# Kernel tuning notes

Hardware: AMD Instinct MI355X
Metric: run time of the kernel (lower is better)

Reference implementation:

```python
"""One inference step of a hybrid streaming encoder trunk (DEPTH layers), two request groups sharing all weights.

Layer (pre-RMSNorm, plain residual adds):
  x += 1/2 * SwiGLU_1(RMSNorm(x))
  h  = RMSNorm(x);  z = h @ w_in  (one combined input projection, columns split among head groups)
     head group A (4 heads x 128): HGRN2 gated linear recurrence with state expansion, chunkwise form
     head group B (4 heads x 128): causal chunked spatial gating unit (gMLP), 128-position chunks
  x += concat(o_A, o_B) @ w_out   (one output projection)
  x += 1/2 * SwiGLU_2(RMSNorm(x))
final RMSNorm.

Inputs:
  x_prompt   (BATCH, SEQ, D_MODEL)          first SEQ frames of BATCH new streams, positions 0..SEQ-1
  x_sample   (DEC_BATCH, DEC_SEQ, D_MODEL)   next frames of running streams, positions PAST_LEN..PAST_LEN+DEC_SEQ-1
  state_hgrn (DEPTH, DEC_BATCH, N_HGRN_HEADS, HGRN_HEAD_DIM, HGRN_HEAD_DIM)  carried HGRN2 matrix state
  weights (see setup_inputs)
Outputs (tuple):
  y_prompt            (BATCH, SEQ, D_MODEL)
  y_sample            (DEC_BATCH, DEC_SEQ, D_MODEL)
  state_hgrn_prompt   (DEPTH, BATCH, N_HGRN_HEADS, HGRN_HEAD_DIM, HGRN_HEAD_DIM)     final HGRN2 state of the prompt streams
  state_hgrn_sample   (DEPTH, DEC_BATCH, N_HGRN_HEADS, HGRN_HEAD_DIM, HGRN_HEAD_DIM) updated HGRN2 state of the sample streams
  state_sgu_v_sample  (DEPTH, DEC_BATCH, DEC_SEQ, D_SGU)  normalised v rows of the new (partial) 128-position chunk
"""
import jax, jax.numpy as jnp
from jax import lax

D_MODEL = 1024
BATCH = 32
SEQ = 2048
DEPTH = 4
DEC_BATCH = 32
DEC_SEQ = 64

CHUNK = 64
D_MIX = D_MODEL
D_HGRN = D_MIX // 2
N_HGRN_HEADS = 4
HGRN_HEAD_DIM = D_HGRN // N_HGRN_HEADS
D_SGU = D_MIX - D_HGRN
N_SGU_HEADS = 4
SGU_HEAD_DIM = D_SGU // N_SGU_HEADS
SGU_CHUNK = 128
D_FF = 2816
FFN_RESIDUAL_WEIGHT = 0.5
D_IN = 4 * D_HGRN + 2 * D_SGU
EPS = 1e-6


def rms_norm(x, g):
    x32 = x.astype(jnp.float32)
    y = x32 * lax.rsqrt(jnp.mean(x32 * x32, axis=-1, keepdims=True) + EPS)
    return (y * g.astype(jnp.float32)).astype(x.dtype)


def swiglu(x, w1, w3, w2):
    return (jax.nn.silu(x @ w1) * (x @ w3)) @ w2


def layer_lower_bounds(lb_logits):
    p = jax.nn.softmax(lb_logits.astype(jnp.float32), axis=0)
    return jnp.cumsum(p, axis=0) - p[0:1]


def gla_block_step(S, blk):
    q, k, v, logf = blk
    c = q.shape[2]
    b = jnp.cumsum(logf, axis=2)
    o_inter = jnp.einsum('bhtk,bhkv->bhtv', q * jnp.exp(b), S)
    mask = jnp.tril(jnp.ones((c, c), dtype=bool))[:, :, None]
    diff = b[:, :, :, None, :] - b[:, :, None, :, :]
    decay = jnp.exp(jnp.where(mask, diff, -jnp.inf))
    att = jnp.einsum('bhtk,bhtsk,bhsk->bhts', q, decay, k)
    o = o_inter + jnp.einsum('bhts,bhsv->bhtv', att, v)
    b_last = b[:, :, -1, :]
    S_new = jnp.exp(b_last)[..., None] * S + jnp.einsum(
        'bhsk,bhsv->bhkv', k * jnp.exp(b_last[:, :, None, :] - b), v)
    return S_new, o


def hgrn2_mixer(zq, zf, zi, zg, lb, out_gain, S0):
    B, L, _ = zq.shape
    H, Dh = N_HGRN_HEADS, HGRN_HEAD_DIM
    heads = lambda t: t.astype(jnp.float32).reshape(B, L, H, Dh)
    q = jax.nn.silu(heads(zq)) * (Dh ** -0.5)
    f = lb.reshape(H, Dh) + (1.0 - lb.reshape(H, Dh)) * jax.nn.sigmoid(heads(zf))
    logf = jnp.log(f)
    k = 1.0 - f
    v = heads(zi)
    c = min(L, CHUNK)
    n = L // c
    to_blocks = lambda t: t.reshape(B, n, c, H, Dh).transpose(1, 0, 3, 2, 4)
    S_fin, o = lax.scan(gla_block_step, S0, (to_blocks(q), to_blocks(k), to_blocks(v), to_blocks(logf)))
    o = o.transpose(1, 0, 3, 2, 4).reshape(B, L, H, Dh)
    o = o * lax.rsqrt(jnp.mean(o * o, axis=-1, keepdims=True) + EPS) * out_gain.astype(jnp.float32).reshape(H, Dh)
    o = o * jax.nn.silu(heads(zg))
    return o.reshape(B, L, D_HGRN).astype(zq.dtype), S_fin


def sgu_mixer(zu, zv, ln_g, ln_b, w_s, b_s):
    B, L, _ = zu.shape
    Hs, Ch = N_SGU_HEADS, SGU_HEAD_DIM
    c = min(L, SGU_CHUNK)
    n = L // c
    u = jax.nn.gelu(zu).reshape(B, L, Hs, Ch)
    v = jax.nn.gelu(zv).astype(jnp.float32).reshape(B, L, Hs, Ch)
    mu = jnp.mean(v, axis=-1, keepdims=True)
    var = jnp.mean(jnp.square(v - mu), axis=-1, keepdims=True)
    vn = (v - mu) * lax.rsqrt(var + EPS) * ln_g.astype(jnp.float32).reshape(Hs, Ch) \
        + ln_b.astype(jnp.float32).reshape(Hs, Ch)
    vn = vn.astype(zu.dtype)
    ws = jnp.tril(w_s[:, :c, :c])
    mixed = jnp.einsum('hts,bnshd->bnthd', ws, vn.reshape(B, n, c, Hs, Ch)) \
        + b_s[:, :c].T[None, None, :, :, None]
    out = u * mixed.reshape(B, L, Hs, Ch)
    return out.reshape(B, L, D_SGU), vn.reshape(B, L, D_SGU)


def trunk(x, S0_stack, lbs, norm_ffn1, ffn1_w1, ffn1_w3, ffn1_w2, norm_mix, w_in, hgrn_out_norm,
          sgu_ln_g, sgu_ln_b, sgu_w_s, sgu_b_s, w_out, norm_ffn2, ffn2_w1, ffn2_w3, ffn2_w2, final_norm):
    states, vrows = [], []
    cuts = [D_HGRN, 2 * D_HGRN, 3 * D_HGRN, 4 * D_HGRN, 4 * D_HGRN + D_SGU]
    for l in range(DEPTH):
        x = x + FFN_RESIDUAL_WEIGHT * swiglu(rms_norm(x, norm_ffn1[l]), ffn1_w1[l], ffn1_w3[l], ffn1_w2[l])
        h = rms_norm(x, norm_mix[l])
        zq, zf, zi, zg, zu, zv = jnp.split(h @ w_in[l], cuts, axis=-1)
        o_a, S = hgrn2_mixer(zq, zf, zi, zg, lbs[l], hgrn_out_norm[l], S0_stack[l].astype(jnp.float32))
        o_b, vn = sgu_mixer(zu, zv, sgu_ln_g[l], sgu_ln_b[l], sgu_w_s[l], sgu_b_s[l])
        x = x + jnp.concatenate([o_a, o_b.astype(o_a.dtype)], axis=-1) @ w_out[l]
        x = x + FFN_RESIDUAL_WEIGHT * swiglu(rms_norm(x, norm_ffn2[l]), ffn2_w1[l], ffn2_w3[l], ffn2_w2[l])
        states.append(S)
        vrows.append(vn)
    return rms_norm(x, final_norm), jnp.stack(states), jnp.stack(vrows)


def setup_inputs(seed: int = 0) -> dict:
    key = jax.random.key(seed)
    ks = jax.random.split(key, 24)
    f32 = jnp.float32
    nrm = lambda k, shape, s: jax.random.normal(k, shape, f32) * s
    gain = lambda k, shape: 1.0 + 0.02 * jax.random.normal(k, shape, f32)
    return {
        "x_prompt": nrm(ks[0], (BATCH, SEQ, D_MODEL), 1.0),
        "x_sample": nrm(ks[1], (DEC_BATCH, DEC_SEQ, D_MODEL), 1.0),
        "state_hgrn": nrm(ks[2], (DEPTH, DEC_BATCH, N_HGRN_HEADS, HGRN_HEAD_DIM, HGRN_HEAD_DIM), 0.5),
        "lb_logits": nrm(ks[3], (DEPTH, D_HGRN), 1.0),
        "norm_ffn1": gain(ks[4], (DEPTH, D_MODEL)),
        "ffn1_w1": nrm(ks[5], (DEPTH, D_MODEL, D_FF), D_MODEL ** -0.5),
        "ffn1_w3": nrm(ks[6], (DEPTH, D_MODEL, D_FF), D_MODEL ** -0.5),
        "ffn1_w2": nrm(ks[7], (DEPTH, D_FF, D_MODEL), D_FF ** -0.5),
        "norm_mix": gain(ks[8], (DEPTH, D_MODEL)),
        "w_in": nrm(ks[9], (DEPTH, D_MODEL, D_IN), D_MODEL ** -0.5),
        "hgrn_out_norm": gain(ks[10], (DEPTH, D_HGRN)),
        "sgu_ln_g": gain(ks[11], (DEPTH, D_SGU)),
        "sgu_ln_b": nrm(ks[12], (DEPTH, D_SGU), 0.02),
        "sgu_w_s": nrm(ks[13], (DEPTH, N_SGU_HEADS, SGU_CHUNK, SGU_CHUNK), SGU_CHUNK ** -0.5),
        "sgu_b_s": gain(ks[14], (DEPTH, N_SGU_HEADS, SGU_CHUNK)),
        "w_out": nrm(ks[15], (DEPTH, D_MIX, D_MODEL), D_MIX ** -0.5),
        "norm_ffn2": gain(ks[16], (DEPTH, D_MODEL)),
        "ffn2_w1": nrm(ks[17], (DEPTH, D_MODEL, D_FF), D_MODEL ** -0.5),
        "ffn2_w3": nrm(ks[18], (DEPTH, D_MODEL, D_FF), D_MODEL ** -0.5),
        "ffn2_w2": nrm(ks[19], (DEPTH, D_FF, D_MODEL), D_FF ** -0.5),
        "final_norm": gain(ks[20], (D_MODEL,)),
    }


def reference(x_prompt, x_sample, state_hgrn, lb_logits, norm_ffn1, ffn1_w1, ffn1_w3, ffn1_w2, norm_mix,
              w_in, hgrn_out_norm, sgu_ln_g, sgu_ln_b, sgu_w_s, sgu_b_s, w_out, norm_ffn2, ffn2_w1,
              ffn2_w3, ffn2_w2, final_norm):
    lbs = layer_lower_bounds(lb_logits)
    weights = (norm_ffn1, ffn1_w1, ffn1_w3, ffn1_w2, norm_mix, w_in, hgrn_out_norm, sgu_ln_g, sgu_ln_b,
               sgu_w_s, sgu_b_s, w_out, norm_ffn2, ffn2_w1, ffn2_w3, ffn2_w2, final_norm)
    zeros = jnp.zeros((DEPTH, x_prompt.shape[0], N_HGRN_HEADS, HGRN_HEAD_DIM, HGRN_HEAD_DIM), jnp.float32)
    y_prompt, s_prompt, _ = trunk(x_prompt, zeros, lbs, *weights)
    y_sample, s_sample, v_sample = trunk(x_sample, state_hgrn, lbs, *weights)
    state_hgrn_prompt = s_prompt.astype(x_prompt.dtype)
    state_hgrn_sample = s_sample.astype(state_hgrn.dtype)
    state_sgu_v_sample = v_sample.astype(x_sample.dtype)
    return (y_prompt, y_sample, state_hgrn_prompt, state_hgrn_sample, state_sgu_v_sample)
```

## Files before the change

### kernel.hip

```cpp
#include <hip/hip_runtime.h>
#include <hip/hip_cooperative_groups.h>
#include <cstdio>
#include <cstdint>
namespace cg = cooperative_groups;
namespace pg8 {
#define PG8_LAS __attribute__((address_space(3)))
typedef unsigned short bf16_t;
typedef short bf16x8 __attribute__((ext_vector_type(8)));
typedef float f32x4 __attribute__((ext_vector_type(4)));
typedef unsigned u32x4 __attribute__((ext_vector_type(4)));
constexpr int BM = 256, BK = 64, HALF = 128, HTB = HALF * BK * 2  , STAGE_BYTES = 8 * HTB, NXCD = 8, WGM = 8;

__host__ __device__ __forceinline__ int lds_byte(int r, int c) { const int st = (r >> 4) * 2 + (c >> 5), rr = r & 15, cc = c & 31, ob = rr * 64 + cc * 2; return st * 1024 + (ob ^ (((ob >> 9) & 1) << 5)); }
__host__ __device__ __forceinline__ void stage_rc(int b, int& R, int& C) { const int st = b / 1024, sb = b % 1024, swz = sb ^ (((sb >> 9) & 1) << 5); R = (st >> 1) * 16 + swz / 64; C = (st & 1) * 32 + (swz % 64) / 2; }
__host__ __device__ __forceinline__ int perm32(int rho) { const int n = rho >> 4, i = rho & 15; return 8 * (i >> 2) + 4 * n + (i & 3); }

struct Unit { int pm, pn; };
struct Gemm { const bf16_t* A; const bf16_t* Bt; int M, N, K; };

struct StaticOrder {
    int nM, nN, nwg, G, c;
    __host__ __device__ void init(int M, int N, int G_, int c_) { nM = M / BM; nN = N / BM; nwg = nM * nN; G = G_; c = c_; }
    __host__ __device__ bool next(int i, Unit& u) const {
        const long L = (long)i * G + c; if (L >= nwg) return false;
// ... 228 lines not shown
constexpr size_t WS_XG = ((WS_W + NL * SZ_WLAYER + 4095) / 4096) * 4096;
constexpr size_t WS_Z = WS_XG + (size_t)MROWS * DM * 2;
constexpr size_t WS_O = WS_Z + (size_t)MROWS * DIN * 2;
constexpr size_t WS_SSQ = WS_O + (size_t)MROWS * DM * 2;
constexpr size_t WS_CTR = WS_SSQ + (size_t)13 * MROWS * 16 * 4;
constexpr size_t WS_BAR = WS_CTR + 4096;
constexpr size_t WS_END = WS_BAR + 16384;
constexpr size_t OUT_STP = (size_t)MROWS * DM, OUT_STS = OUT_STP + (size_t)NL * 32 * 4 * 128 * 128, OUT_VS = OUT_STS + (size_t)NL * 32 * 4 * 128 * 128;

struct Params {
    const float *x_prompt, *x_sample, *state_in, *lb_logits, *norm_ffn1, *f1w1, *f1w3, *f1w2, *norm_mix, *w_in, *hgrn_gain, *sgu_g, *sgu_b, *sgu_w, *sgu_bs, *w_out, *norm_ffn2, *f2w1, *f2w3, *f2w2, *final_norm;
    float* out; unsigned char* ws;
};

__device__ __forceinline__ float bf2f(bf16 v) { return __uint_as_float(((unsigned)v) << 16); }
__device__ __forceinline__ unsigned f2bf(float f) { unsigned u = __float_as_uint(f); return (u + 0x7fffu + ((u >> 16) & 1u)) >> 16; }
__device__ __forceinline__ unsigned pk2(float lo, float hi) { return pg8::cvt_pk_bf16(lo, hi); }
__device__ __forceinline__ float lo_f(unsigned w) { return __uint_as_float(w << 16); }
__device__ __forceinline__ float hi_f(unsigned w) { return __uint_as_float(w & 0xffff0000u); }
__device__ __forceinline__ float silu_f(float x) { return x / (1.0f + __expf(-x)); }
__device__ __forceinline__ float gelu_f(float x) { const float u = 1.5957691216f * (x + 0.044715f * x * x * x); return x / (1.0f + __expf(-u)); }
__device__ __forceinline__ float wave_sum(float v) {
#pragma unroll
    for (int o = 1; o < 64; o <<= 1) v += __shfl_xor(v, o);
    return v;
}
#define LDS_WAIT() asm volatile("s_waitcnt lgkmcnt(0)" ::: "memory")
#define MFMA16(a, b, c) __builtin_amdgcn_mfma_f32_16x16x32_bf16((a), (b), (c), 0, 0, 0)

#define XB_TMO      128
#define XB_XCNT(j)  (256  + 64 * (j))
#define XB_XSUB(j)  (1280 + 64 * (j))
#define XB_XGEN(j)  (2304 + 64 * (j))
#define XB_TOP      3328
#define XB_TOPGEN   3392
#define XCD_BAR_WORDS 3456
#define XB_SPIN_CAP (1u << 18)

__device__ __forceinline__ unsigned xb_ld(unsigned* p)              { return __hip_atomic_load(p, __ATOMIC_RELAXED, __HIP_MEMORY_SCOPE_AGENT); }
__device__ __forceinline__ unsigned xb_add(unsigned* p, unsigned v) { return __hip_atomic_fetch_add(p, v, __ATOMIC_RELAXED, __HIP_MEMORY_SCOPE_AGENT); }
__device__ __forceinline__ unsigned xb_xcc_id() { return (unsigned)__builtin_amdgcn_s_getreg((3 << 11) | 20) & 0xFu; }
#define XB_SPIN(cond, bar) do { unsigned _sp = 0; while (cond) { __builtin_amdgcn_s_sleep(1); \
    if ((++_sp & 255u) == 0u) { if (xb_ld(&(bar)[XB_TMO])) break; if (_sp > XB_SPIN_CAP) { atomicAdd(&(bar)[XB_TMO], 1u); break; } } } } while (0)

struct XcdBarrier {
    unsigned* bar; unsigned x;
    volatile LAS unsigned* st;
};

__device__ __forceinline__ XcdBarrier xcd_barrier_post(unsigned* bar, volatile LAS unsigned* st) {
    XcdBarrier b; b.bar = bar; b.x = xb_xcc_id(); b.st = st;
    if (threadIdx.x == 0) (void)xb_add(&bar[XB_XCNT(b.x)], 1u);
    return b;
}
__device__ __forceinline__ void xcd_barrier_complete(unsigned* bar, unsigned x, unsigned& nloc, unsigned& nx) {
    const unsigned G = gridDim.x * gridDim.y * gridDim.z;
    unsigned sum, cnt, mine, sp = 0u;
    for (;;) {
        sum = 0u; cnt = 0u; mine = 0u;
#pragma unroll
        for (unsigned j = 0; j < 16; ++j) { const unsigned c = xb_ld(&bar[XB_XCNT(j)]); sum += c; cnt += (c > 0u) ? 1u : 0u; mine = (j == x) ? c : mine; }
        if (sum == G) break;
        __builtin_amdgcn_s_sleep(1);
        if ((++sp & 255u) == 0u) { if (xb_ld(&bar[XB_TMO])) break; if (sp > XB_SPIN_CAP) { atomicAdd(&bar[XB_TMO], 1u); break; } }
    }
    nloc = mine > 0u ? mine : 1u; nx = cnt > 0u ? cnt : 1u;
}

__device__ __forceinline__ void xcd_barrier(const XcdBarrier& b) {
    asm volatile("s_waitcnt vmcnt(0)" ::: "memory");
    __syncthreads();
    if (threadIdx.x == 0) {
        unsigned* bar = b.bar;
        __builtin_amdgcn_s_waitcnt(0);
        unsigned nloc = b.st[0], nx = b.st[1];
        if (nloc == 0u) { xcd_barrier_complete(bar, b.x, nloc, nx); b.st[0] = nloc; b.st[1] = nx; }
        const unsigned old = xb_add(&bar[XB_XSUB(b.x)], 1u);
        const unsigned gen = old / nloc;
        if (old + 1u == (gen + 1u) * nloc) {
            __builtin_amdgcn_fence(__ATOMIC_RELEASE, "agent");
            asm volatile("s_waitcnt vmcnt(0)" ::: "memory");
            const unsigned og = xb_add(&bar[XB_TOP], 1u);
            const unsigned tg = og / nx;
            if (og + 1u == (tg + 1u) * nx) xb_add(&bar[XB_TOPGEN], 1u);
            else XB_SPIN(xb_ld(&bar[XB_TOPGEN]) == tg, bar);
            __builtin_amdgcn_fence(__ATOMIC_ACQUIRE, "agent");
            xb_add(&bar[XB_XGEN(b.x)], 1u);
            asm volatile("s_waitcnt vmcnt(0)" ::: "memory");
        } else {
            XB_SPIN(xb_ld(&bar[XB_XGEN(b.x)]) == gen, bar);
            __builtin_amdgcn_fence(__ATOMIC_ACQUIRE, "agent");
            asm volatile("s_waitcnt vmcnt(0)" ::: "memory");
        }
    }
    __syncthreads();
}

__device__ __forceinline__ void tr_item(const float* W, int K, int N, bf16* WT, int k0, int n0, int drow0, LAS float* scr, int lane) {
#pragma unroll 8
    for (int i = 0; i < 32; ++i) { const int kk = 2 * i + (lane >> 5); scr[kk * 33 + (lane & 31)] = W[(size_t)(k0 + kk) * N + n0 + (lane & 31)]; }
    LDS_WAIT();
    const int c = lane & 7;
#pragma unroll
    for (int j = 0; j < 4; ++j) { const int n = (lane >> 3) + 8 * j; const LAS float* s = scr + (8 * c) * 33 + n;
        u32x4 o; o.x = pk2(s[0 * 33], s[1 * 33]); o.y = pk2(s[2 * 33], s[3 * 33]); o.z = pk2(s[4 * 33], s[5 * 33]); o.w = pk2(s[6 * 33], s[7 * 33]);
        *(u32x4*)(WT + (size_t)(drow0 + n) * K + k0 + 8 * c) = o; }
    LDS_WAIT();
}
__device__ __forceinline__ void prologue(LAS unsigned char* lds, const Params& p) {
    int tid_ = threadIdx.x; asm volatile("" : "+v"(tid_)); const int tid = tid_, lane = tid & 63, wave = tid >> 6;
    const int gw = blockIdx.x * NWAVES + wave, NGW = gridDim.x * NWAVES;
    LAS float* scr = (LAS float*)(lds + wave * 16384);
    constexpr int I_UP = (DM / 64) * (DFF / 32), I_DN = (DFF / 64) * (DM / 32), I_IN = (DM / 64) * (DIN / 32), I_OUT = (DM / 64) * (DM / 32);
    constexpr int I_LAYER = 6 * I_UP + I_IN + I_OUT;
    static_assert(I_UP == I_DN, "item counts");
    for (int it = gw; it < NL * I_LAYER; it += NGW) {
        const int l = it / I_LAYER; int r = it % I_LAYER;
        bf16* wl = (bf16*)(p.ws + WS_W + (size_t)l * SZ_WLAYER);
        const size_t oup = (size_t)l * DM * DFF, oin = (size_t)l * DM * DIN, oout = (size_t)l * DM * DM;
        if (r < 2 * I_UP) {
            const int w3 = r >= I_UP; r -= w3 * I_UP; const int kb = r / (DFF / 32), nb = r % (DFF / 32), n0 = 32 * nb;
            tr_item((w3 ? p.f1w3 : p.f1w1) + oup, DM, DFF, (bf16*)((unsigned char*)wl + OFF_W13A), 64 * kb, n0, (n0 >> 7) * 256 + (n0 & 127) + w3 * 128 - 0, scr, lane); continue; }
        r -= 2 * I_UP;
        if (r < I_DN) { const int kb = r / (DM / 32), nb = r % (DM / 32); tr_item(p.f1w2 + oup, DFF, DM, (bf16*)((unsigned char*)wl + OFF_W2A), 64 * kb, 32 * nb, 32 * nb, scr, lane); continue; }
        r -= I_DN;
        if (r < I_IN) { const int kb = r / (DIN / 32), nb = r % (DIN / 32); tr_item(p.w_in + oin, DM, DIN, (bf16*)((unsigned char*)wl + OFF_WIN), 64 * kb, 32 * nb, 32 * nb, scr, lane); continue; }
        r -= I_IN;
        if (r < I_OUT) { const int kb = r / (DM / 32), nb = r % (DM / 32); tr_item(p.w_out + oout, DM, DM, (bf16*)((unsigned char*)wl + OFF_WOUT), 64 * kb, 32 * nb, 32 * nb, scr, lane); continue; }
        r -= I_OUT;
        if (r < 2 * I_UP) {
            const int w3 = r >= I_UP; r -= w3 * I_UP; const int kb = r / (DFF / 32), nb = r % (DFF / 32), n0 = 32 * nb;
            tr_item((w3 ? p.f2w3 : p.f2w1) + oup, DM, DFF, (bf16*)((unsigned char*)wl + OFF_W13B), 64 * kb, n0, (n0 >> 7) * 256 + (n0 & 127) + w3 * 128, scr, lane); continue; }
        r -= 2 * I_UP;
        { const int kb = r / (DM / 32), nb = r % (DM / 32); tr_item(p.f2w2 + oup, DFF, DM, (bf16*)((unsigned char*)wl + OFF_W2B), 64 * kb, 32 * nb, 32 * nb, scr, lane); }
    }
    float* X = p.out; bf16* XG = (bf16*)(p.ws + WS_XG); float* ssq = (float*)(p.ws + WS_SSQ);
    for (int m = gw; m < MROWS; m += NGW) {
        const float* src = m < MP ? p.x_prompt + (size_t)m * DM : p.x_sample + (size_t)(m - MP) * DM;
        float ss = 0.f;
#pragma unroll
        for (int j = 0; j < 4; ++j) {
            const f32x4 v = ((const f32x4*)src)[lane + 64 * j]; const f32x4 g = ((const f32x4*)p.norm_ffn1)[lane + 64 * j];
            ss += (v[0] * v[0] + v[1] * v[1]) + (v[2] * v[2] + v[3] * v[3]);
            ((f32x4*)(X + (size_t)m * DM))[lane + 64 * j] = v;
            u32x2 w; w.x = pk2(v[0] * g[0], v[1] * g[1]); w.y = pk2(v[2] * g[2], v[3] * g[3]);
            ((u32x2*)(XG + (size_t)m * DM))[lane + 64 * j] = w;
        }
        ss = wave_sum(ss);
        if (lane < 16) ssq[(size_t)m * 16 + lane] = lane == 0 ? ss : 0.f;
    }
    if (blockIdx.x == 0) { if (tid < 64) ((unsigned*)(p.ws + WS_CTR))[tid] = 0u; for (int i = tid; i < XCD_BAR_WORDS; i += NTHREADS) ((unsigned*)(p.ws + WS_BAR))[i] = 0u; }
}

constexpr int H_QA = 0, H_KA = 17408, H_OF = 0, H_KAT = 34816, H_VT = 53248, H_P = 71680, H_ST = 80896, H_SEG = 115712, H_EREF = 117760, H_DEC = 118272, H_SC = 118784;
constexpr int PQ = 136, PT = 72, POF = 132;
__device__ __forceinline__ void hgrn_seq(LAS unsigned char* lds, const Params& p, int l, int b, int h, bool samp) {
    int tid_ = threadIdx.x; asm volatile("" : "+v"(tid_)); const int tid = tid_, lane = tid & 63, w = tid >> 6, fr = lane & 15, fq = lane >> 4;
    const int c = tid & 127, seg = tid >> 7;
    LAS bf16* QA = (LAS bf16*)(lds + H_QA); LAS bf16* KA = (LAS bf16*)(lds + H_KA); LAS bf16* KAT = (LAS bf16*)(lds + H_KAT); LAS bf16* VT = (LAS bf16*)(lds + H_VT);
    LAS bf16* PP = (LAS bf16*)(lds + H_P); LAS bf16* ST = (LAS bf16*)(lds + H_ST); LAS float* OF = (LAS float*)(lds + H_OF);
    LAS float* SEG = (LAS float*)(lds + H_SEG); LAS float* EREF = (LAS float*)(lds + H_EREF); LAS float* DEC = (LAS float*)(lds + H_DEC); LAS float* SC = (LAS float*)(lds + H_SC);
    const bf16* Z = (const bf16*)(p.ws + WS_Z); bf16* O = (bf16*)(p.ws + WS_O);
    float lbv;
    { const float* lg = p.lb_logits + h * 128 + c; const float a0 = lg[0], a1 = lg[512], a2 = lg[1024], a3 = lg[1536];
      const float mx = fmaxf(fmaxf(a0, a1), fmaxf(a2, a3)); const float e0 = __expf(a0 - mx), e1 = __expf(a1 - mx), e2 = __expf(a2 - mx), e3 = __expf(a3 - mx);
      const float cum = (l >= 1 ? e1 : 0.f) + (l >= 2 ? e2 : 0.f) + (l >= 3 ? e3 : 0.f); lbv = cum / (e0 + e1 + e2 + e3); }
    const size_t sbase = (size_t)((l * 32 + b) * 4 + h) * 16384;
    f32x4 S[8];
#pragma unroll
    for (int kt = 0; kt < 8; ++kt)
#pragma unroll
        for (int r = 0; r < 4; ++r) S[kt][r] = samp ? p.state_in[sbase + (size_t)(kt * 16 + 4 * fq + r) * 128 + w * 16 + fr] : 0.f;
    const int nch = samp ? 1 : 32, rbase = samp ? MP + b * 64 : b * 2048;
    const float* gain = p.hgrn_gain + l * 512 + h * 128;
#pragma unroll 1
    for (int n = 0; n < nch; ++n) {
        const int rowc = rbase + n * 64;
        float bl[16], qv[16], kv[16]; unsigned vv[16];
        float run = 0.f;
        { const bf16* zp = Z + (size_t)(rowc + seg * 16) * DIN + h * 128 + c;
#pragma unroll
          for (int i = 0; i < 16; ++i) {
              const float zq = bf2f(zp[(size_t)i * DIN]), zf = bf2f(zp[(size_t)i * DIN + 512]); vv[i] = zp[(size_t)i * DIN + 1024];
              const float sg = 1.0f / (1.0f + __expf(-zf)); const float f = lbv + (1.0f - lbv) * sg;
              run += __logf(f); bl[i] = run; qv[i] = silu_f(zq) * 0.08838834764831845f; kv[i] = 1.0f - f; } }
        SEG[seg * 128 + c] = run;
        __syncthreads();
        { const float s0 = SEG[c], s1 = SEG[128 + c], s2 = SEG[256 + c], s3 = SEG[384 + c];
          const float pre = (seg > 0 ? s0 : 0.f) + (seg > 1 ? s1 : 0.f) + (seg > 2 ? s2 : 0.f), ref = s0 + s1, tot = ref + s2 + s3;
          unsigned kat[8], vtp[8];
#pragma unroll
          for (int i = 0; i < 16; i += 2) {
              const float b0 = pre + bl[i], b1 = pre + bl[i + 1];
              const float qa0 = qv[i] * __expf(fminf(b0 - ref, 80.f)), qa1 = qv[i + 1] * __expf(fminf(b1 - ref, 80.f));
              const float ka0 = kv[i] * __expf(fminf(ref - b0, 80.f)), ka1 = kv[i + 1] * __expf(fminf(ref - b1, 80.f));
              const unsigned kp = pk2(ka0, ka1), qp = pk2(qa0, qa1);
              QA[(seg * 16 + i) * PQ + c] = (bf16)(qp & 0xffffu); QA[(seg * 16 + i + 1) * PQ + c] = (bf16)(qp >> 16);
              KA[(seg * 16 + i) * PQ + c] = (bf16)(kp & 0xffffu); KA[(seg * 16 + i + 1) * PQ + c] = (bf16)(kp >> 16);
              kat[i >> 1] = kp; vtp[i >> 1] = vv[i] | (vv[i + 1] << 16); }
          *(LAS u32x4*)(KAT + c * PT + seg * 16) = (u32x4){kat[0], kat[1], kat[2], kat[3]}; *(LAS u32x4*)(KAT + c * PT + seg * 16 + 8) = (u32x4){kat[4], kat[5], kat[6], kat[7]};
          *(LAS u32x4*)(VT + c * PT + seg * 16) = (u32x4){vtp[0], vtp[1], vtp[2], vtp[3]}; *(LAS u32x4*)(VT + c * PT + seg * 16 + 8) = (u32x4){vtp[4], vtp[5], vtp[6], vtp[7]};
          if (seg == 0) { EREF[c] = __expf(ref); DEC[c] = __expf(tot); SC[c] = __expf(tot - ref); } }
        __syncthreads();
#pragma unroll
        for (int kt = 0; kt < 8; ++kt) { const int k0 = kt * 16 + 4 * fq; const f32x4 er = *(const LAS f32x4*)(EREF + k0);
            u32x2 wv; wv.x = pk2(S[kt][0] * er[0], S[kt][1] * er[1]); wv.y = pk2(S[kt][2] * er[2], S[kt][3] * er[3]);
            *(LAS u32x2*)(ST + (w * 16 + fr) * PQ + k0) = wv; }
        { const int tt = w >> 1;
#pragma unroll
          for (int j = 0; j < 2; ++j) { const int st = (w & 1) * 2 + j; f32x4 a4 = (f32x4){0.f, 0.f, 0.f, 0.f};
              if (st <= tt) {
#pragma unroll
                  for (int ks = 0; ks < 4; ++ks) { const bf16x8 a = *(const LAS bf16x8*)(KA + (st * 16 + fr) * PQ + ks * 32 + fq * 8); const bf16x8 bb = *(const LAS bf16x8*)(QA + (tt * 16 + fr) * PQ + ks * 32 + fq * 8); a4 = MFMA16(a, bb, a4); } }
              const int t = tt * 16 + fr, s0 = st * 16 + 4 * fq;
              u32x2 wv; wv.x = pk2(s0 + 0 <= t ? a4[0] : 0.f, s0 + 1 <= t ? a4[1] : 0.f); wv.y = pk2(s0 + 2 <= t ? a4[2] : 0.f, s0 + 3 <= t ? a4[3] : 0.f);
              *(LAS u32x2*)(PP + t * PT + s0) = wv; } }
        __syncthreads();
        const int tt = w & 3, vt0 = (w >> 2) * 4;
        f32x4 oacc[4];
#pragma unroll
        for (int j = 0; j < 4; ++j) oacc[j] = (f32x4){0.f, 0.f, 0.f, 0.f};
#pragma unroll
        for (int ks = 0; ks < 4; ++ks) { const bf16x8 bb = *(const LAS bf16x8*)(QA + (tt * 16 + fr) * PQ + ks * 32 + fq * 8);
#pragma unroll
            for (int j = 0; j < 4; ++j) { const bf16x8 a = *(const LAS bf16x8*)(ST + ((vt0 + j) * 16 + fr) * PQ + ks * 32 + fq * 8); oacc[j] = MFMA16(a, bb, oacc[j]); } }
#pragma unroll
        for (int ks = 0; ks < 2; ++ks) { const bf16x8 bb = *(const LAS bf16x8*)(PP + (tt * 16 + fr) * PT + ks * 32 + fq * 8);
#pragma unroll
            for (int j = 0; j < 4; ++j) { const bf16x8 a = *(const LAS bf16x8*)(VT + ((vt0 + j) * 16 + fr) * PT + ks * 32 + fq * 8); oacc[j] = MFMA16(a, bb, oacc[j]); } }
        { f32x4 pacc[8];
#pragma unroll
          for (int kt = 0; kt < 8; ++kt) pacc[kt] = (f32x4){0.f, 0.f, 0.f, 0.f};
#pragma unroll
          for (int ks = 0; ks < 2; ++ks) { const bf16x8 bb = *(const LAS bf16x8*)(VT + (w * 16 + fr) * PT + ks * 32 + fq * 8);
#pragma unroll
              for (int kt = 0; kt < 8; ++kt) { const bf16x8 a = *(const LAS bf16x8*)(KAT + (kt * 16 + fr) * PT + ks * 32 + fq * 8); pacc[kt] = MFMA16(a, bb, pacc[kt]); } }
#pragma unroll
          for (int kt = 0; kt < 8; ++kt) { const int k0 = kt * 16 + 4 * fq; const f32x4 de = *(const LAS f32x4*)(DEC + k0), sc = *(const LAS f32x4*)(SC + k0); S[kt] = de * S[kt] + sc * pacc[kt]; } }
        __syncthreads();
#pragma unroll
        for (int j = 0; j < 4; ++j) *(LAS f32x4*)(OF + (tt * 16 + fr) * POF + (vt0 + j) * 16 + 4 * fq) = oacc[j];
        __syncthreads();
        { const int t = tid >> 3, c0 = (tid & 7) * 16;
          f32x4 ov[4]; float ss = 0.f;
#pragma unroll
          for (int q = 0; q < 4; ++q) { ov[q] = *(const LAS f32x4*)(OF + t * POF + c0 + 4 * q); ss += (ov[q][0] * ov[q][0] + ov[q][1] * ov[q][1]) + (ov[q][2] * ov[q][2] + ov[q][3] * ov[q][3]); }
          ss += __shfl_xor(ss, 1); ss += __shfl_xor(ss, 2); ss += __shfl_xor(ss, 4);
          const float rstd = rsqrtf(ss * (1.0f / 128.0f) + EPS);
          const u32x4* zg = (const u32x4*)(Z + (size_t)(rowc + t) * DIN + 1536 + h * 128 + c0);
          u32x4 outw[2];
#pragma unroll
          for (int hh = 0; hh < 2; ++hh) { const u32x4 zw = zg[hh];
#pragma unroll
              for (int e = 0; e < 4; ++e) { const int ci = hh * 8 + e * 2; const f32x4 gq = *(const f32x4*)(gain + c0 + (ci & ~3));
                  const float o0 = ov[ci >> 2][ci & 3] * rstd * gq[ci & 3] * silu_f(lo_f(zw[e])), o1 = ov[(ci + 1) >> 2][(ci + 1) & 3] * rstd * gq[(ci + 1) & 3] * silu_f(hi_f(zw[e]));
                  outw[hh][e] = pk2(o0, o1); } }
          u32x4* op = (u32x4*)(O + (size_t)(rowc + t) * DM + h * 128 + c0); op[0] = outw[0]; op[1] = outw[1]; }
        __syncthreads();
    }
    float* so = p.out + (samp ? OUT_STS : OUT_STP) + sbase;
#pragma unroll
    for (int kt = 0; kt < 8; ++kt)
#pragma unroll
        for (int r = 0; r < 4; ++r) so[(size_t)(kt * 16 + 4 * fq + r) * 128 + w * 16 + fr] = S[kt][r];
}

constexpr int G_WT = 0, G_VNT = 34816, G_BS = 69632;
__device__ __forceinline__ void sgu_unit(LAS unsigned char* lds, const Params& p, int l, int u) {
    int tid_ = threadIdx.x; asm volatile("" : "+v"(tid_)); const int tid = tid_, lane = tid & 63, w = tid >> 6, fr = lane & 15, fq = lane >> 4;
    const bool samp = u >= 2048; const int us = samp ? u - 2048 : u; const int hs = us & 3, ch = us >> 2;
    const int C = samp ? 64 : 128, row0 = samp ? MP + ch * 64 : ch * 128;
    LAS bf16* WT = (LAS bf16*)(lds + G_WT); LAS bf16* VNT = (LAS bf16*)(lds + G_VNT); LAS float* BS = (LAS float*)(lds + G_BS);
    const bf16* Z = (const bf16*)(p.ws + WS_Z); bf16* O = (bf16*)(p.ws + WS_O);
    const int t4 = tid >> 2, q0 = (tid & 3) * 32;
    if (t4 < C) {
        const float* wsrc = p.sgu_w + (size_t)(l * 4 + hs) * 16384 + t4 * 128 + q0;
#pragma unroll
        for (int q = 0; q < 4; ++q) { const f32x4 a = *(const f32x4*)(wsrc + 8 * q), bq = *(const f32x4*)(wsrc + 8 * q + 4); const int s = q0 + 8 * q;
            u32x4 o; o.x = pk2(s + 0 <= t4 ? a[0] : 0.f, s + 1 <= t4 ? a[1] : 0.f); o.y = pk2(s + 2 <= t4 ? a[2] : 0.f, s + 3 <= t4 ? a[3] : 0.f);
            o.z = pk2(s + 4 <= t4 ? bq[0] : 0.f, s + 5 <= t4 ? bq[1] : 0.f); o.w = pk2(s + 6 <= t4 ? bq[2] : 0.f, s + 7 <= t4 ? bq[3] : 0.f);
            *(LAS u32x4*)(WT + t4 * PQ + s) = o; }
        const u32x4* zv = (const u32x4*)(Z + (size_t)(row0 + t4) * DIN + 2560 + hs * 128 + q0);
        float v[32]; float sm = 0.f;
#pragma unroll
        for (int q = 0; q < 4; ++q) { const u32x4 zw = zv[q];
#pragma unroll
            for (int e = 0; e < 4; ++e) { v[q * 8 + e * 2] = gelu_f(lo_f(zw[e])); v[q * 8 + e * 2 + 1] = gelu_f(hi_f(zw[e])); sm += v[q * 8 + e * 2] + v[q * 8 + e * 2 + 1]; } }
        sm += __shfl_xor(sm, 1); sm += __shfl_xor(sm, 2);
        const float mu = sm * (1.0f / 128.0f); float vs = 0.f;
#pragma unroll
        for (int j = 0; j < 32; ++j) { v[j] -= mu; vs += v[j] * v[j]; }
        vs += __shfl_xor(vs, 1); vs += __shfl_xor(vs, 2);
        const float rstd = rsqrtf(vs * (1.0f / 128.0f) + EPS);
        const float* lg = p.sgu_g + l * 512 + hs * 128 + q0; const float* lb = p.sgu_b + l * 512 + hs * 128 + q0;
        float* vo = p.out + OUT_VS + ((size_t)(l * 32 + ch) * 64 + t4) * 512 + hs * 128 + q0;
#pragma unroll
        for (int q = 0; q < 8; ++q) { const f32x4 g4 = *(const f32x4*)(lg + 4 * q), b4 = *(const f32x4*)(lb + 4 * q); f32x4 r;
#pragma unroll
            for (int e = 0; e < 4; ++e) { r[e] = v[4 * q + e] * rstd * g4[e] + b4[e]; VNT[(q0 + 4 * q + e) * PQ + t4] = (bf16)f2bf(r[e]); }
            if (samp) *(f32x4*)(vo + 4 * q) = r; }
    }
    if (tid < 128) BS[tid] = p.sgu_bs[(l * 4 + hs) * 128 + tid];
    __syncthreads();
    if (w * 16 < C) {
        const int nks = (w >> 1) + 1;
        f32x4 acc[8];
#pragma unroll
        for (int dt = 0; dt < 8; ++dt) acc[dt] = (f32x4){0.f, 0.f, 0.f, 0.f};
#pragma unroll 1
        for (int ks = 0; ks < nks; ++ks) { const bf16x8 bb = *(const LAS bf16x8*)(WT + (w * 16 + fr) * PQ + ks * 32 + fq * 8);
#pragma unroll
            for (int dt = 0; dt < 8; ++dt) { const bf16x8 a = *(const LAS bf16x8*)(VNT + (dt * 16 + fr) * PQ + ks * 32 + fq * 8); acc[dt] = MFMA16(a, bb, acc[dt]); } }
        const int t = w * 16 + fr; const float bias = BS[t];
        const bf16* zu = Z + (size_t)(row0 + t) * DIN + 2048 + hs * 128; bf16* op = O + (size_t)(row0 + t) * DM + 512 + hs * 128;
#pragma unroll
        for (int dt = 0; dt < 8; ++dt) { const int d = dt * 16 + 4 * fq; const u32x2 zw = *(const u32x2*)(zu + d);
            u32x2 o; o.x = pk2(gelu_f(lo_f(zw.x)) * (acc[dt][0] + bias), gelu_f(hi_f(zw.x)) * (acc[dt][1] + bias)); o.y = pk2(gelu_f(lo_f(zw.y)) * (acc[dt][2] + bias), gelu_f(hi_f(zw.y)) * (acc[dt][3] + bias));
            *(u32x2*)(op + d) = o; }
    }
    __syncthreads();
}

__device__ __forceinline__ void mixer_phase(LAS unsigned char* lds, const Params& p, int l, int rep = 0) {
    for (int q = blockIdx.x; q < 256; q += gridDim.x) { if (q < 128) hgrn_seq(lds, p, l, q >> 2, q & 3, false); else hgrn_seq(lds, p, l, (q - 128) >> 2, (q - 128) & 3, true); }
    LAS int* slot = (LAS int*)(lds + LDS_BYTES - 256);
    unsigned* ctr = (unsigned*)(p.ws + WS_CTR) + l + 4 * rep;
    for (;;) {
        __syncthreads();
        if (threadIdx.x == 0) *slot = (int)atomicAdd(ctr, 1u);
        __syncthreads();
        const int u = *slot;
        if (u >= 2048 + 128) break;
        sgu_unit(lds, p, l, u);
    }
}

__device__ __forceinline__ void final_norm_phase(const Params& p) {
    int tid_ = threadIdx.x; asm volatile("" : "+v"(tid_)); const int tid = tid_, lane = tid & 63, wave = tid >> 6;
    const int gw = blockIdx.x * NWAVES + wave, NGW = gridDim.x * NWAVES;
    const float* ssq = (const float*)(p.ws + WS_SSQ) + (size_t)12 * MROWS * 16;
    for (int m = gw; m < MROWS; m += NGW) {
        const float rs = pg8::row_rstd(ssq, m);
        f32x4* xr = (f32x4*)(p.out + (size_t)m * DM);
#pragma unroll
        for (int j = 0; j < 4; ++j) { const f32x4 v = xr[lane + 64 * j]; const f32x4 g = ((const f32x4*)p.final_norm)[lane + 64 * j]; xr[lane + 64 * j] = v * rs * g; }
    }
}

__global__ void __launch_bounds__(NTHREADS, 2) fwd_megakernel(Params p) {
    extern __shared__ __attribute__((aligned(16))) unsigned char lds_raw[];
    LAS unsigned char* lds = (LAS unsigned char*)lds_raw;
    cg::grid_group grid = cg::this_grid();
    const int G = gridDim.x, bid = blockIdx.x;
    float* X = p.out; bf16* XG = (bf16*)(p.ws + WS_XG); bf16* ZB = (bf16*)(p.ws + WS_Z); bf16* OB = (bf16*)(p.ws + WS_O); float* ssq = (float*)(p.ws + WS_SSQ);
    volatile LAS unsigned* bst = (volatile LAS unsigned*)(lds + LDS_BYTES - 128);
    if (threadIdx.x == 0) { bst[0] = 0u; bst[1] = 0u; }
    prologue(lds, p);
    grid.sync();
    const XcdBarrier bar = xcd_barrier_post((unsigned*)(p.ws + WS_BAR), bst);
#pragma unroll 1
    for (int l = 0; l < NL; ++l) {
        const unsigned char* wl = p.ws + WS_W + (size_t)l * SZ_WLAYER;
        {
            pg8::Gemm g{XG, (const bf16*)(wl + OFF_W13A), MROWS, 2 * DFF, DM}; pg8::StaticOrder S; S.init(MROWS, 2 * DFF, G, bid);
            pg8::EpiSwiglu E{ZB, DFF, ssq + (size_t)(3 * l) * MROWS * 16};
            pg8::gemm_phase<pg8::EpiSwiglu, pg8::StaticOrder, true, true>(lds, g, S, E);
        }
        xcd_barrier(bar);
        {
            pg8::Gemm g{ZB, (const bf16*)(wl + OFF_W2A), MROWS, DM, DFF}; pg8::StaticOrder S; S.init(MROWS, DM, G, bid);
            pg8::EpiResid E{X, XG, p.norm_mix + l * DM, ssq + (size_t)(3 * l + 1) * MROWS * 16, 0.5f};
            pg8::gemm_phase<pg8::EpiResid, pg8::StaticOrder, true, true>(lds, g, S, E);
        }
        xcd_barrier(bar);
        {
            pg8::Gemm g{XG, (const bf16*)(wl + OFF_WIN), MROWS, DIN, DM}; pg8::StaticOrder S; S.init(MROWS, DIN, G, bid);
            pg8::EpiScale E{ZB, DIN, ssq + (size_t)(3 * l + 1) * MROWS * 16};
            pg8::gemm_phase<pg8::EpiScale, pg8::StaticOrder, true, true>(lds, g, S, E);
        }
        xcd_barrier(bar);
#ifndef MIX_REPEAT
#define MIX_REPEAT 1
#endif
#pragma unroll 1
        for (int rep = 0; rep < MIX_REPEAT; ++rep) { mixer_phase(lds, p, l, rep); xcd_barrier(bar); }
        {
            pg8::Gemm g{OB, (const bf16*)(wl + OFF_WOUT), MROWS, DM, DM}; pg8::StaticOrder S; S.init(MROWS, DM, G, bid);
            pg8::EpiResid E{X, XG, p.norm_ffn2 + l * DM, ssq + (size_t)(3 * l + 2) * MROWS * 16, 1.0f};
            pg8::gemm_phase<pg8::EpiResid, pg8::StaticOrder, true, true>(lds, g, S, E);
        }
        xcd_barrier(bar);
        {
            pg8::Gemm g{XG, (const bf16*)(wl + OFF_W13B), MROWS, 2 * DFF, DM}; pg8::StaticOrder S; S.init(MROWS, 2 * DFF, G, bid);
            pg8::EpiSwiglu E{ZB, DFF, ssq + (size_t)(3 * l + 2) * MROWS * 16};
            pg8::gemm_phase<pg8::EpiSwiglu, pg8::StaticOrder, true, true>(lds, g, S, E);
        }
        xcd_barrier(bar);
        {
            pg8::Gemm g{ZB, (const bf16*)(wl + OFF_W2B), MROWS, DM, DFF}; pg8::StaticOrder S; S.init(MROWS, DM, G, bid);
            pg8::EpiResid E{X, XG, l < NL - 1 ? p.norm_ffn1 + (l + 1) * DM : p.final_norm, ssq + (size_t)(3 * l + 3) * MROWS * 16, 0.5f};
            pg8::gemm_phase<pg8::EpiResid, pg8::StaticOrder, true, true>(lds, g, S, E);
        }
        xcd_barrier(bar);
    }
    final_norm_phase(p);
}

extern "C" void kernel_launch(void* const* d_in, const int* in_sizes, int n_in, void* d_out, int out_size, void* d_ws, size_t ws_size, hipStream_t stream) {
    static int grid = 0;
    if (grid == 0) {
        if (n_in != 21 || ws_size < WS_END) { fprintf(stderr, "kernel_launch: unexpected n_in %d or ws_size %zu (need %zu)\n", n_in, ws_size, (size_t)WS_END); grid = -1; return; }
        if (hipFuncSetAttribute((const void*)fwd_megakernel, hipFuncAttributeMaxDynamicSharedMemorySize, LDS_BYTES) != hipSuccess) { fprintf(stderr, "kernel_launch: hipFuncSetAttribute failed\n"); grid = -1; return; }
// ... 19 lines not shown
```

Before: 15.77 ms.

## Restructure HGRN2 chunk loop: prefetch next chunk, in-register output norm, fewer barriers

Reworks the per-chunk HGRN2 recurrence. Each of the 8 waves now handles 8 rows with two channels per lane, and the next chunk's q/f/i inputs are prefetched into registers while the current chunk is processed. The output RMSNorm is done directly from MFMA accumulators using a small LDS row-sum-of-squares buffer, which removes the fp32 OF staging tile and two __syncthreads. Plain barriers are replaced by s_barrier with lgkmcnt waits, and the sigmoid uses a fast reciprocal. The costs are higher register pressure from the prefetched values, and a slightly different numeric path from the fast rcp.

```diff
diff --git a/kernel.hip b/kernel.hip
--- a/kernel.hip
+++ b/kernel.hip
@@ -404,19 +404,23 @@
     if (blockIdx.x == 0) { if (tid < 64) ((unsigned*)(p.ws + WS_CTR))[tid] = 0u; for (int i = tid; i < XCD_BAR_WORDS; i += NTHREADS) ((unsigned*)(p.ws + WS_BAR))[i] = 0u; }
 }
 
-constexpr int H_QA = 0, H_KA = 17408, H_OF = 0, H_KAT = 34816, H_VT = 53248, H_P = 71680, H_ST = 80896, H_SEG = 115712, H_EREF = 117760, H_DEC = 118272, H_SC = 118784;
-constexpr int PQ = 136, PT = 72, POF = 132;
+constexpr int H_QA = 0, H_KA = 17408, H_KAT = 34816, H_VT = 53248, H_P = 71680, H_ST = 80896, H_SEG = 115712, H_EREF = 119808, H_DEC = 120320, H_SC = 120832, H_RS = 121344;
+constexpr int PQ = 136, PT = 72;
+#define WG_BAR() do { asm volatile("s_waitcnt lgkmcnt(0)" ::: "memory"); __builtin_amdgcn_s_barrier(); asm volatile("" ::: "memory"); } while (0)
+__device__ __forceinline__ float sigm_f(float x) { return __builtin_amdgcn_rcpf(1.0f + __expf(-x)); }
 __device__ __forceinline__ void hgrn_seq(LAS unsigned char* lds, const Params& p, int l, int b, int h, bool samp) {
     int tid_ = threadIdx.x; asm volatile("" : "+v"(tid_)); const int tid = tid_, lane = tid & 63, w = tid >> 6, fr = lane & 15, fq = lane >> 4;
-    const int c = tid & 127, seg = tid >> 7;
     LAS bf16* QA = (LAS bf16*)(lds + H_QA); LAS bf16* KA = (LAS bf16*)(lds + H_KA); LAS bf16* KAT = (LAS bf16*)(lds + H_KAT); LAS bf16* VT = (LAS bf16*)(lds + H_VT);
-    LAS bf16* PP = (LAS bf16*)(lds + H_P); LAS bf16* ST = (LAS bf16*)(lds + H_ST); LAS float* OF = (LAS float*)(lds + H_OF);
-    LAS float* SEG = (LAS float*)(lds + H_SEG); LAS float* EREF = (LAS float*)(lds + H_EREF); LAS float* DEC = (LAS float*)(lds + H_DEC); LAS float* SC = (LAS float*)(lds + H_SC);
+    LAS bf16* PP = (LAS bf16*)(lds + H_P); LAS bf16* ST = (LAS bf16*)(lds + H_ST);
+    LAS float* SEG = (LAS float*)(lds + H_SEG); LAS float* EREF = (LAS float*)(lds + H_EREF); LAS float* DEC = (LAS float*)(lds + H_DEC); LAS float* SC = (LAS float*)(lds + H_SC); LAS float* RS = (LAS float*)(lds + H_RS);
     const bf16* Z = (const bf16*)(p.ws + WS_Z); bf16* O = (bf16*)(p.ws + WS_O);
-    float lbv;
-    { const float* lg = p.lb_logits + h * 128 + c; const float a0 = lg[0], a1 = lg[512], a2 = lg[1024], a3 = lg[1536];
-      const float mx = fmaxf(fmaxf(a0, a1), fmaxf(a2, a3)); const float e0 = __expf(a0 - mx), e1 = __expf(a1 - mx), e2 = __expf(a2 - mx), e3 = __expf(a3 - mx);
-      const float cum = (l >= 1 ? e1 : 0.f) + (l >= 2 ? e2 : 0.f) + (l >= 3 ? e3 : 0.f); lbv = cum / (e0 + e1 + e2 + e3); }
+    typedef float f32x2 __attribute__((ext_vector_type(2)));
+    float lbv0, lbv1;
+    { const float* lg = p.lb_logits + h * 128 + 2 * lane; const f32x2 a0 = *(const f32x2*)lg, a1 = *(const f32x2*)(lg + 512), a2 = *(const f32x2*)(lg + 1024), a3 = *(const f32x2*)(lg + 1536);
+      { const float mx = fmaxf(fmaxf(a0.x, a1.x), fmaxf(a2.x, a3.x)); const float e0 = __expf(a0.x - mx), e1 = __expf(a1.x - mx), e2 = __expf(a2.x - mx), e3 = __expf(a3.x - mx);
+        lbv0 = ((l >= 1 ? e1 : 0.f) + (l >= 2 ? e2 : 0.f) + (l >= 3 ? e3 : 0.f)) / (e0 + e1 + e2 + e3); }
+      { const float mx = fmaxf(fmaxf(a0.y, a1.y), fmaxf(a2.y, a3.y)); const float e0 = __expf(a0.y - mx), e1 = __expf(a1.y - mx), e2 = __expf(a2.y - mx), e3 = __expf(a3.y - mx);
+        lbv1 = ((l >= 1 ? e1 : 0.f) + (l >= 2 ? e2 : 0.f) + (l >= 3 ? e3 : 0.f)) / (e0 + e1 + e2 + e3); } }
     const size_t sbase = (size_t)((l * 32 + b) * 4 + h) * 16384;
     f32x4 S[8];
 #pragma unroll
@@ -424,51 +428,69 @@
 #pragma unroll
         for (int r = 0; r < 4; ++r) S[kt][r] = samp ? p.state_in[sbase + (size_t)(kt * 16 + 4 * fq + r) * 128 + w * 16 + fr] : 0.f;
     const int nch = samp ? 1 : 32, rbase = samp ? MP + b * 64 : b * 2048;
-    const float* gain = p.hgrn_gain + l * 512 + h * 128;
+    const int tt = w & 3, vt0 = (w >> 2) * 4;
+    f32x4 gq[4];
+#pragma unroll
+    for (int j = 0; j < 4; ++j) gq[j] = *(const f32x4*)(p.hgrn_gain + l * 512 + h * 128 + (vt0 + j) * 16 + 4 * fq);
+    unsigned cq[8], cf[8], ci[8];
+    { const bf16* zp = Z + (size_t)(rbase + w * 8) * DIN + h * 128 + 2 * lane;
+#pragma unroll
+      for (int i = 0; i < 8; ++i) { cq[i] = *(const unsigned*)(zp + (size_t)i * DIN); cf[i] = *(const unsigned*)(zp + (size_t)i * DIN + 512); ci[i] = *(const unsigned*)(zp + (size_t)i * DIN + 1024); } }
 #pragma unroll 1
     for (int n = 0; n < nch; ++n) {
         const int rowc = rbase + n * 64;
-        float bl[16], qv[16], kv[16]; unsigned vv[16];
-        float run = 0.f;
-        { const bf16* zp = Z + (size_t)(rowc + seg * 16) * DIN + h * 128 + c;
-#pragma unroll
-          for (int i = 0; i < 16; ++i) {
-              const float zq = bf2f(zp[(size_t)i * DIN]), zf = bf2f(zp[(size_t)i * DIN + 512]); vv[i] = zp[(size_t)i * DIN + 1024];
-              const float sg = 1.0f / (1.0f + __expf(-zf)); const float f = lbv + (1.0f - lbv) * sg;
-              run += __logf(f); bl[i] = run; qv[i] = silu_f(zq) * 0.08838834764831845f; kv[i] = 1.0f - f; } }
-        SEG[seg * 128 + c] = run;
-        __syncthreads();
-        { const float s0 = SEG[c], s1 = SEG[128 + c], s2 = SEG[256 + c], s3 = SEG[384 + c];
-          const float pre = (seg > 0 ? s0 : 0.f) + (seg > 1 ? s1 : 0.f) + (seg > 2 ? s2 : 0.f), ref = s0 + s1, tot = ref + s2 + s3;
-          unsigned kat[8], vtp[8];
-#pragma unroll
-          for (int i = 0; i < 16; i += 2) {
-              const float b0 = pre + bl[i], b1 = pre + bl[i + 1];
-              const float qa0 = qv[i] * __expf(fminf(b0 - ref, 80.f)), qa1 = qv[i + 1] * __expf(fminf(b1 - ref, 80.f));
-              const float ka0 = kv[i] * __expf(fminf(ref - b0, 80.f)), ka1 = kv[i + 1] * __expf(fminf(ref - b1, 80.f));
-              const unsigned kp = pk2(ka0, ka1), qp = pk2(qa0, qa1);
-              QA[(seg * 16 + i) * PQ + c] = (bf16)(qp & 0xffffu); QA[(seg * 16 + i + 1) * PQ + c] = (bf16)(qp >> 16);
-              KA[(seg * 16 + i) * PQ + c] = (bf16)(kp & 0xffffu); KA[(seg * 16 + i + 1) * PQ + c] = (bf16)(kp >> 16);
-              kat[i >> 1] = kp; vtp[i >> 1] = vv[i] | (vv[i + 1] << 16); }
-          *(LAS u32x4*)(KAT + c * PT + seg * 16) = (u32x4){kat[0], kat[1], kat[2], kat[3]}; *(LAS u32x4*)(KAT + c * PT + seg * 16 + 8) = (u32x4){kat[4], kat[5], kat[6], kat[7]};
-          *(LAS u32x4*)(VT + c * PT + seg * 16) = (u32x4){vtp[0], vtp[1], vtp[2], vtp[3]}; *(LAS u32x4*)(VT + c * PT + seg * 16 + 8) = (u32x4){vtp[4], vtp[5], vtp[6], vtp[7]};
-          if (seg == 0) { EREF[c] = __expf(ref); DEC[c] = __expf(tot); SC[c] = __expf(tot - ref); } }
-        __syncthreads();
+        u32x2 zgp[4];
+#pragma unroll
+        for (int j = 0; j < 4; ++j) zgp[j] = *(const u32x2*)(Z + (size_t)(rowc + tt * 16 + fr) * DIN + 1536 + h * 128 + (vt0 + j) * 16 + 4 * fq);
+        float bl0[8], bl1[8], qv0[8], qv1[8], kv0[8], kv1[8]; unsigned vv[8];
+        float run0 = 0.f, run1 = 0.f;
+#pragma unroll
+        for (int i = 0; i < 8; ++i) {
+            const float f0 = lbv0 + (1.0f - lbv0) * sigm_f(lo_f(cf[i])), f1 = lbv1 + (1.0f - lbv1) * sigm_f(hi_f(cf[i]));
+            run0 += __logf(f0); run1 += __logf(f1); bl0[i] = run0; bl1[i] = run1; kv0[i] = 1.0f - f0; kv1[i] = 1.0f - f1;
+            const float zq0 = lo_f(cq[i]), zq1 = hi_f(cq[i]);
+            qv0[i] = zq0 * sigm_f(zq0) * 0.08838834764831845f; qv1[i] = zq1 * sigm_f(zq1) * 0.08838834764831845f; vv[i] = ci[i]; }
+        *(LAS f32x2*)(SEG + w * 128 + 2 * lane) = (f32x2){run0, run1};
+        if (n + 1 < nch) {
+            const bf16* zp = Z + (size_t)(rowc + 64 + w * 8) * DIN + h * 128 + 2 * lane;
+#pragma unroll
+            for (int i = 0; i < 8; ++i) { cq[i] = *(const unsigned*)(zp + (size_t)i * DIN); cf[i] = *(const unsigned*)(zp + (size_t)i * DIN + 512); ci[i] = *(const unsigned*)(zp + (size_t)i * DIN + 1024); } }
+        WG_BAR();
+        { float pre0 = 0.f, pre1 = 0.f, ref0 = 0.f, ref1 = 0.f, tot0 = 0.f, tot1 = 0.f;
+#pragma unroll
+          for (int s = 0; s < 8; ++s) { const f32x2 sv = *(const LAS f32x2*)(SEG + s * 128 + 2 * lane);
+              if (s < w) { pre0 += sv.x; pre1 += sv.y; } if (s < 4) { ref0 += sv.x; ref1 += sv.y; } tot0 += sv.x; tot1 += sv.y; }
+          unsigned kat0[4], kat1[4], vt0w[4], vt1w[4];
+#pragma unroll
+          for (int i = 0; i < 8; i += 2) {
+              float ka0[2], ka1[2];
+#pragma unroll
+              for (int e = 0; e < 2; ++e) {
+                  const float d0 = pre0 + bl0[i + e] - ref0, d1 = pre1 + bl1[i + e] - ref1;
+                  const float qa0 = qv0[i + e] * __expf(fminf(d0, 80.f)), qa1 = qv1[i + e] * __expf(fminf(d1, 80.f));
+                  ka0[e] = kv0[i + e] * __expf(fminf(-d0, 80.f)); ka1[e] = kv1[i + e] * __expf(fminf(-d1, 80.f));
+                  *(LAS unsigned*)(QA + (w * 8 + i + e) * PQ + 2 * lane) = pk2(qa0, qa1);
+                  *(LAS unsigned*)(KA + (w * 8 + i + e) * PQ + 2 * lane) = pk2(ka0[e], ka1[e]); }
+              kat0[i >> 1] = pk2(ka0[0], ka0[1]); kat1[i >> 1] = pk2(ka1[0], ka1[1]);
+              vt0w[i >> 1] = (vv[i] & 0xffffu) | (vv[i + 1] << 16); vt1w[i >> 1] = (vv[i] >> 16) | (vv[i + 1] & 0xffff0000u); }
+          *(LAS u32x4*)(KAT + (2 * lane) * PT + w * 8) = (u32x4){kat0[0], kat0[1], kat0[2], kat0[3]}; *(LAS u32x4*)(KAT + (2 * lane + 1) * PT + w * 8) = (u32x4){kat1[0], kat1[1], kat1[2], kat1[3]};
+          *(LAS u32x4*)(VT + (2 * lane) * PT + w * 8) = (u32x4){vt0w[0], vt0w[1], vt0w[2], vt0w[3]}; *(LAS u32x4*)(VT + (2 * lane + 1) * PT + w * 8) = (u32x4){vt1w[0], vt1w[1], vt1w[2], vt1w[3]};
+          if (w == 0) { *(LAS f32x2*)(EREF + 2 * lane) = (f32x2){__expf(ref0), __expf(ref1)}; *(LAS f32x2*)(DEC + 2 * lane) = (f32x2){__expf(tot0), __expf(tot1)}; *(LAS f32x2*)(SC + 2 * lane) = (f32x2){__expf(tot0 - ref0), __expf(tot1 - ref1)}; } }
+        WG_BAR();
 #pragma unroll
         for (int kt = 0; kt < 8; ++kt) { const int k0 = kt * 16 + 4 * fq; const f32x4 er = *(const LAS f32x4*)(EREF + k0);
             u32x2 wv; wv.x = pk2(S[kt][0] * er[0], S[kt][1] * er[1]); wv.y = pk2(S[kt][2] * er[2], S[kt][3] * er[3]);
             *(LAS u32x2*)(ST + (w * 16 + fr) * PQ + k0) = wv; }
-        { const int tt = w >> 1;
+        { const int pt = w >> 1;
 #pragma unroll
           for (int j = 0; j < 2; ++j) { const int st = (w & 1) * 2 + j; f32x4 a4 = (f32x4){0.f, 0.f, 0.f, 0.f};
-              if (st <= tt) {
-#pragma unroll
-                  for (int ks = 0; ks < 4; ++ks) { const bf16x8 a = *(const LAS bf16x8*)(KA + (st * 16 + fr) * PQ + ks * 32 + fq * 8); const bf16x8 bb = *(const LAS bf16x8*)(QA + (tt * 16 + fr) * PQ + ks * 32 + fq * 8); a4 = MFMA16(a, bb, a4); } }
-              const int t = tt * 16 + fr, s0 = st * 16 + 4 * fq;
+              if (st <= pt) {
+#pragma unroll
+                  for (int ks = 0; ks < 4; ++ks) { const bf16x8 a = *(const LAS bf16x8*)(KA + (st * 16 + fr) * PQ + ks * 32 + fq * 8); const bf16x8 bb = *(const LAS bf16x8*)(QA + (pt * 16 + fr) * PQ + ks * 32 + fq * 8); a4 = MFMA16(a, bb, a4); } }
+              const int t = pt * 16 + fr, s0 = st * 16 + 4 * fq;
               u32x2 wv; wv.x = pk2(s0 + 0 <= t ? a4[0] : 0.f, s0 + 1 <= t ? a4[1] : 0.f); wv.y = pk2(s0 + 2 <= t ? a4[2] : 0.f, s0 + 3 <= t ? a4[3] : 0.f);
               *(LAS u32x2*)(PP + t * PT + s0) = wv; } }
-        __syncthreads();
-        const int tt = w & 3, vt0 = (w >> 2) * 4;
+        WG_BAR();
         f32x4 oacc[4];
 #pragma unroll
         for (int j = 0; j < 4; ++j) oacc[j] = (f32x4){0.f, 0.f, 0.f, 0.f};
@@ -480,6 +502,11 @@
         for (int ks = 0; ks < 2; ++ks) { const bf16x8 bb = *(const LAS bf16x8*)(PP + (tt * 16 + fr) * PT + ks * 32 + fq * 8);
 #pragma unroll
             for (int j = 0; j < 4; ++j) { const bf16x8 a = *(const LAS bf16x8*)(VT + ((vt0 + j) * 16 + fr) * PT + ks * 32 + fq * 8); oacc[j] = MFMA16(a, bb, oacc[j]); } }
+        { float ss = 0.f;
+#pragma unroll
+          for (int j = 0; j < 4; ++j) ss += (oacc[j][0] * oacc[j][0] + oacc[j][1] * oacc[j][1]) + (oacc[j][2] * oacc[j][2] + oacc[j][3] * oacc[j][3]);
+          ss += __shfl_xor(ss, 16); ss += __shfl_xor(ss, 32);
+          if (fq == 0) RS[(w >> 2) * 64 + tt * 16 + fr] = ss; }
         { f32x4 pacc[8];
 #pragma unroll
           for (int kt = 0; kt < 8; ++kt) pacc[kt] = (f32x4){0.f, 0.f, 0.f, 0.f};
@@ -489,27 +516,16 @@
               for (int kt = 0; kt < 8; ++kt) { const bf16x8 a = *(const LAS bf16x8*)(KAT + (kt * 16 + fr) * PT + ks * 32 + fq * 8); pacc[kt] = MFMA16(a, bb, pacc[kt]); } }
 #pragma unroll
           for (int kt = 0; kt < 8; ++kt) { const int k0 = kt * 16 + 4 * fq; const f32x4 de = *(const LAS f32x4*)(DEC + k0), sc = *(const LAS f32x4*)(SC + k0); S[kt] = de * S[kt] + sc * pacc[kt]; } }
-        __syncthreads();
-#pragma unroll
-        for (int j = 0; j < 4; ++j) *(LAS f32x4*)(OF + (tt * 16 + fr) * POF + (vt0 + j) * 16 + 4 * fq) = oacc[j];
-        __syncthreads();
-        { const int t = tid >> 3, c0 = (tid & 7) * 16;
-          f32x4 ov[4]; float ss = 0.f;
-#pragma unroll
-          for (int q = 0; q < 4; ++q) { ov[q] = *(const LAS f32x4*)(OF + t * POF + c0 + 4 * q); ss += (ov[q][0] * ov[q][0] + ov[q][1] * ov[q][1]) + (ov[q][2] * ov[q][2] + ov[q][3] * ov[q][3]); }
-          ss += __shfl_xor(ss, 1); ss += __shfl_xor(ss, 2); ss += __shfl_xor(ss, 4);
-          const float rstd = rsqrtf(ss * (1.0f / 128.0f) + EPS);
-          const u32x4* zg = (const u32x4*)(Z + (size_t)(rowc + t) * DIN + 1536 + h * 128 + c0);
-          u32x4 outw[2];
-#pragma unroll
-          for (int hh = 0; hh < 2; ++hh) { const u32x4 zw = zg[hh];
-#pragma unroll
-              for (int e = 0; e < 4; ++e) { const int ci = hh * 8 + e * 2; const f32x4 gq = *(const f32x4*)(gain + c0 + (ci & ~3));
-                  const float o0 = ov[ci >> 2][ci & 3] * rstd * gq[ci & 3] * silu_f(lo_f(zw[e])), o1 = ov[(ci + 1) >> 2][(ci + 1) & 3] * rstd * gq[(ci + 1) & 3] * silu_f(hi_f(zw[e]));
-                  outw[hh][e] = pk2(o0, o1); } }
-          u32x4* op = (u32x4*)(O + (size_t)(rowc + t) * DM + h * 128 + c0); op[0] = outw[0]; op[1] = outw[1]; }
-        __syncthreads();
-    }
+        WG_BAR();
+        { const int t = tt * 16 + fr; const float rstd = rsqrtf((RS[t] + RS[64 + t]) * (1.0f / 128.0f) + EPS);
+          bf16* op = O + (size_t)(rowc + t) * DM + h * 128 + 4 * fq;
+#pragma unroll
+          for (int j = 0; j < 4; ++j) { const float g0 = lo_f(zgp[j].x), g1 = hi_f(zgp[j].x), g2 = lo_f(zgp[j].y), g3 = hi_f(zgp[j].y);
+              u32x2 o; o.x = pk2(oacc[j][0] * rstd * gq[j][0] * (g0 * sigm_f(g0)), oacc[j][1] * rstd * gq[j][1] * (g1 * sigm_f(g1)));
+              o.y = pk2(oacc[j][2] * rstd * gq[j][2] * (g2 * sigm_f(g2)), oacc[j][3] * rstd * gq[j][3] * (g3 * sigm_f(g3)));
+              *(u32x2*)(op + (vt0 + j) * 16) = o; } }
+    }
+    WG_BAR();
     float* so = p.out + (samp ? OUT_STS : OUT_STP) + sbase;
 #pragma unroll
     for (int kt = 0; kt < 8; ++kt)
```

Result: faster. 14.75 ms (-6.5%).
